# Kernel optimization log

Measured on AMD Instinct MI355X. Metric: run time of the kernel, lower is better.

The kernel has to match this reference:

```python
"""Hybrid decoder layer with parallel head groups (Hymba-style integration).

One trunk layer:
  h  = x
  hn = RMSNorm(h)
  z  = hn @ W_in, columns partitioned into head groups:
       [conv GLU value (512) | conv GLU gate (512) | q (512) | k (512) | v (512)]
  conv group  (8 channel groups x 64): GLU -> causal depthwise conv (width 31)
              -> LayerNorm over channels -> swish
  attn group  (8 heads x 64): partial rotary (first 16 dims, theta 5e5) on q,k,
              MoBA block-sparse causal attention (blocks of 256, top-min(3,#past)
              past blocks gathered + own block with causal mask)
  h = h + concat(conv_out, attn_out) @ W_out
  h = h + SwiGLU(RMSNorm(h))
  h = h + sigmoid(RMSNorm(h) @ W_gate) * (p[i] @ W_ple)
  y = RMSNorm_final(h)
Inputs: x (BATCH, SEQ, D_MODEL) f32, p (DEPTH, BATCH, SEQ, 256) f32,
positions (BATCH, SEQ) int32, per-layer weights stacked on a leading DEPTH axis.
Output: (BATCH, SEQ, D_MODEL).
"""
import jax, jax.numpy as jnp
from jax import lax

D_MODEL = 1024
BATCH = 8
SEQ = 2048
DEPTH = 1

CONV_CH = 512
ATTN_HEADS = 8
HEAD_DIM = 64
ATTN_WIDTH = ATTN_HEADS * HEAD_DIM
MIX_WIDTH = CONV_CH + ATTN_WIDTH
IN_WIDTH = 2 * CONV_CH + 3 * ATTN_WIDTH
CONV_KERNEL = 31
MOBA_BLOCK = 256
MOBA_TOPK = 3
QUERY_CHUNK = 32
ROPE_THETA = 500000.0
ROPE_DIM = HEAD_DIM // 4
D_FF = -(-8 * D_MODEL // (3 * 256)) * 256
PLE_DIM = 256
EPS = 1e-6


def rmsnorm(x, g):
    xf = x.astype(jnp.float32)
    y = xf * lax.rsqrt(jnp.mean(xf * xf, axis=-1, keepdims=True) + EPS)
    return (y * g.astype(jnp.float32)).astype(x.dtype)


def layernorm(x, g, b):
    xf = x.astype(jnp.float32)
    mu = jnp.mean(xf, axis=-1, keepdims=True)
    var = jnp.mean(jnp.square(xf - mu), axis=-1, keepdims=True)
    y = (xf - mu) * lax.rsqrt(var + EPS)
    return (y * g.astype(jnp.float32) + b.astype(jnp.float32)).astype(x.dtype)


def rope_tables(positions, dtype):
    inv_freq = ROPE_THETA ** (-jnp.arange(0, ROPE_DIM, 2, dtype=jnp.float32) / ROPE_DIM)
    ang = positions.astype(jnp.float32)[..., None] * inv_freq
    return jnp.cos(ang)[:, None].astype(dtype), jnp.sin(ang)[:, None].astype(dtype)


def apply_partial_rope(x, cos, sin):
    half = ROPE_DIM // 2
    x1, x2, rest = x[..., :half], x[..., half:ROPE_DIM], x[..., ROPE_DIM:]
    return jnp.concatenate([x1 * cos - x2 * sin, x2 * cos + x1 * sin, rest], axis=-1)


def conv_mixer(a, g, w_dw, b_dw, ln_g, ln_b):
    u = a * jax.nn.sigmoid(g)
    c = u.shape[-1]
    u = lax.conv_general_dilated(
        u, w_dw.astype(u.dtype)[:, None, :], window_strides=(1,),
        padding=[(CONV_KERNEL - 1, 0)], dimension_numbers=("NWC", "WIO", "NWC"),
        feature_group_count=c) + b_dw.astype(u.dtype)
    return jax.nn.silu(layernorm(u, ln_g, ln_b))


def moba_attention(q, k, v):
    B, H, S, Dh = q.shape
    nb = -(-S // MOBA_BLOCK)
    s_pad = nb * MOBA_BLOCK
    topk = min(MOBA_TOPK, nb)
    pad = ((0, 0), (0, 0), (0, s_pad - S), (0, 0))
    kp = jnp.pad(k, pad)
    vp = jnp.pad(v, pad)
    k_blk = kp.reshape(B, H, nb, MOBA_BLOCK, Dh)
    v_blk = vp.reshape(B, H, nb, MOBA_BLOCK, Dh)
    k_mean = jnp.mean(k_blk.astype(jnp.float32), axis=3)
    scale = Dh ** -0.5
    n_chunks = S // QUERY_CHUNK
    q_chunks = q.reshape(B, H, n_chunks, QUERY_CHUNK, Dh).transpose(2, 0, 1, 3, 4)
    b_idx = jnp.arange(B)[:, None, None, None]
    h_idx = jnp.arange(H)[None, :, None, None]
    neg = jnp.finfo(jnp.float32).min

    def one_chunk(args):
        qc, c = args
        q_start = c * QUERY_CHUNK
        own = q_start // MOBA_BLOCK
        q_pos = q_start + jnp.arange(QUERY_CHUNK)
        gate = jnp.einsum('bhqd,bhnd->bhqn', qc.astype(jnp.float32), k_mean)
        gate = jnp.where(jnp.arange(nb) < own, gate, neg)
        _, sel = lax.top_k(gate, topk)
        slot_valid = jnp.arange(topk) < own
        k_sel = k_blk[b_idx, h_idx, sel]
        v_sel = v_blk[b_idx, h_idx, sel]
        s_sel = jnp.einsum('bhqd,bhqtkd->bhqtk', qc, k_sel).astype(jnp.float32) * scale
        s_sel = jnp.where(slot_valid[:, None], s_sel, neg)
        s_sel = s_sel.reshape(B, H, QUERY_CHUNK, topk * MOBA_BLOCK)
        k_own = lax.dynamic_slice_in_dim(kp, own * MOBA_BLOCK, MOBA_BLOCK, axis=2)
        v_own = lax.dynamic_slice_in_dim(vp, own * MOBA_BLOCK, MOBA_BLOCK, axis=2)
        s_own = jnp.einsum('bhqd,bhkd->bhqk', qc, k_own).astype(jnp.float32) * scale
        k_pos = own * MOBA_BLOCK + jnp.arange(MOBA_BLOCK)
        s_own = jnp.where(k_pos[None, :] <= q_pos[:, None], s_own, neg)
        probs = jax.nn.softmax(jnp.concatenate([s_sel, s_own], axis=-1), axis=-1)
        p_sel = probs[..., :topk * MOBA_BLOCK].reshape(B, H, QUERY_CHUNK, topk, MOBA_BLOCK)
        p_own = probs[..., topk * MOBA_BLOCK:]
        return (jnp.einsum('bhqtk,bhqtkd->bhqd', p_sel.astype(v.dtype), v_sel)
                + jnp.einsum('bhqk,bhkd->bhqd', p_own.astype(v.dtype), v_own))

    out = lax.map(one_chunk, (q_chunks, jnp.arange(n_chunks)))
    return out.transpose(1, 2, 0, 3, 4).reshape(B, H, S, Dh)


def setup_inputs(seed: int = 0) -> dict:
    key = jax.random.key(seed)
    ks = jax.random.split(key, 20)
    f32 = jnp.float32
    nrm = lambda k, shape, s: jax.random.normal(k, shape, f32) * s
    gain = lambda k, shape: 1.0 + 0.05 * jax.random.normal(k, shape, f32)
    return {
        "x": jax.random.normal(ks[0], (BATCH, SEQ, D_MODEL), f32),
        "p": jax.random.normal(ks[1], (DEPTH, BATCH, SEQ, PLE_DIM), f32),
        "positions": jnp.broadcast_to(jnp.arange(SEQ, dtype=jnp.int32), (BATCH, SEQ)),
        "norm_mix_g": gain(ks[2], (DEPTH, D_MODEL)),
        "w_in": nrm(ks[3], (DEPTH, D_MODEL, IN_WIDTH), D_MODEL ** -0.5),
        "conv_w": nrm(ks[4], (DEPTH, CONV_KERNEL, CONV_CH), CONV_KERNEL ** -0.5),
        "conv_b": nrm(ks[5], (DEPTH, CONV_CH), 0.02),
        "conv_ln_g": gain(ks[6], (DEPTH, CONV_CH)),
        "conv_ln_b": nrm(ks[7], (DEPTH, CONV_CH), 0.02),
        "w_out": nrm(ks[8], (DEPTH, MIX_WIDTH, D_MODEL), MIX_WIDTH ** -0.5),
        "norm_ffn_g": gain(ks[9], (DEPTH, D_MODEL)),
        "w_ffn_up": nrm(ks[10], (DEPTH, D_MODEL, 2 * D_FF), D_MODEL ** -0.5),
        "w_ffn_down": nrm(ks[11], (DEPTH, D_FF, D_MODEL), D_FF ** -0.5),
        "norm_ple_g": gain(ks[12], (DEPTH, D_MODEL)),
        "w_ple_gate": nrm(ks[13], (DEPTH, D_MODEL, D_MODEL), D_MODEL ** -0.5),
        "w_ple_proj": nrm(ks[14], (DEPTH, PLE_DIM, D_MODEL), PLE_DIM ** -0.5),
        "final_norm_g": gain(ks[15], (D_MODEL,)),
    }


def reference(x, p, positions, norm_mix_g, w_in, conv_w, conv_b, conv_ln_g, conv_ln_b,
              w_out, norm_ffn_g, w_ffn_up, w_ffn_down, norm_ple_g, w_ple_gate,
              w_ple_proj, final_norm_g):
    B, S, _ = x.shape
    cos, sin = rope_tables(positions, x.dtype)
    splits = [CONV_CH, 2 * CONV_CH, 2 * CONV_CH + ATTN_WIDTH, 2 * CONV_CH + 2 * ATTN_WIDTH]
    to_heads = lambda t: t.reshape(B, S, ATTN_HEADS, HEAD_DIM).transpose(0, 2, 1, 3)
    h = x
    for i in range(DEPTH):
        hn = rmsnorm(h, norm_mix_g[i])
        z = hn @ w_in[i]
        a, g, q, k, v = jnp.split(z, splits, axis=-1)
        conv_out = conv_mixer(a, g, conv_w[i], conv_b[i], conv_ln_g[i], conv_ln_b[i])
        q = apply_partial_rope(to_heads(q), cos, sin)
        k = apply_partial_rope(to_heads(k), cos, sin)
        attn = moba_attention(q, k, to_heads(v))
        attn = attn.transpose(0, 2, 1, 3).reshape(B, S, ATTN_WIDTH)
        h = h + jnp.concatenate([conv_out, attn], axis=-1) @ w_out[i]
        hn = rmsnorm(h, norm_ffn_g[i])
        gt, up = jnp.split(hn @ w_ffn_up[i], 2, axis=-1)
        h = h + (jax.nn.silu(gt) * up) @ w_ffn_down[i]
        gate = jax.nn.sigmoid(rmsnorm(h, norm_ple_g[i]) @ w_ple_gate[i])
        h = h + gate * (p[i].astype(h.dtype) @ w_ple_proj[i])
    return rmsnorm(h, final_norm_g)
```

## Files before the change

### kernel.hip

```cpp
#include <hip/hip_runtime.h>
#include <hip/hip_cooperative_groups.h>
#include <cstdio>
#include <cstdint>
#include <cmath>
namespace cg = cooperative_groups;
#ifndef MK_MULTI_LAUNCH
#define MK_ONE_LAUNCH 1
#endif

#define LAS __attribute__((address_space(3)))
#define GAS __attribute__((address_space(1)))
typedef _Float16 f16_t;
typedef _Float16 f16x8 __attribute__((ext_vector_type(8)));
typedef _Float16 f16x4 __attribute__((ext_vector_type(4)));
typedef _Float16 f16x2 __attribute__((ext_vector_type(2)));
typedef float f32x2 __attribute__((ext_vector_type(2)));
typedef float f32x4 __attribute__((ext_vector_type(4)));
typedef float f32x16 __attribute__((ext_vector_type(16)));
typedef unsigned u32x4 __attribute__((ext_vector_type(4)));
typedef unsigned u32x2 __attribute__((ext_vector_type(2)));

constexpr int BATCH = 8, SEQ = 2048, D = 1024, M = BATCH * SEQ;
constexpr int CONV_CH = 512, NHEAD = 8, HD = 64, AW = 512, INW = 2560, DFF = 2816, PLE = 256, CONVK = 31, MOBA = 256, NBLK = SEQ / MOBA;
constexpr float EPS = 1e-6f;
// ... 108 lines not shown
        } else {
            const int ct = (u.pn - 8) * 256;
#pragma unroll
            for (int ai = 0; ai < 2; ++ai)
#pragma unroll
                for (int m = 0; m < 4; ++m) {
                    const int row = row0 + ai * HALF + m * 16;
#pragma unroll
                    for (int bj = 0; bj < 2; ++bj) {
                        const f32x4 v0 = acc[ai][bj][m][0], v1 = acc[ai][bj][m][1];
                        u32x4 w; w.x = pkh(v0[0], v0[1]); w.y = pkh(v0[2], v0[3]); w.z = pkh(v1[0], v1[1]); w.w = pkh(v1[2], v1[3]);
                        *(u32x4*)(Vb + (size_t)row * AW + ct + bj * HALF + cw) = w;
                    }
                }
        }
    }
};
struct EpiF16 {
    static constexpr bool PERM = true, AFTER_DRAIN = false;
    f16_t* O; int ldc;
    __device__ __forceinline__ void operator()(const f32x4 (&acc)[2][2][4][2], const Unit& u, int wr, int wc, int fr_, int fq_) const {
        int t_ = threadIdx.x; asm volatile("" : "+v"(t_)); const int fr = t_ & 15, fq = (t_ >> 4) & 3;
        const int row0 = u.pm * BM + wr * 64 + fr; const int col0 = u.pn * BM + wc * 32 + 8 * fq;
#pragma unroll
        for (int ai = 0; ai < 2; ++ai)
#pragma unroll
            for (int m = 0; m < 4; ++m) { f16_t* rowp = O + (size_t)(row0 + ai * HALF + m * 16) * ldc + col0;
#pragma unroll
                for (int bj = 0; bj < 2; ++bj) { const f32x4 v0 = acc[ai][bj][m][0], v1 = acc[ai][bj][m][1];
                    u32x4 w; w.x = pkh(v0[0], v0[1]); w.y = pkh(v0[2], v0[3]); w.z = pkh(v1[0], v1[1]); w.w = pkh(v1[2], v1[3]);
                    *(u32x4*)(rowp + bj * HALF) = w; } }
    }
};
struct EpiRes {
    static constexpr bool PERM = false, AFTER_DRAIN = false;
    const float* base; float* out; f16_t* An; float* rowss;
    __device__ __forceinline__ void operator()(const f32x4 (&acc)[2][2][4][2], const Unit& u, int wr, int wc, int fr_, int fq_) const {
        int t_ = threadIdx.x; asm volatile("" : "+v"(t_)); const int fr = t_ & 15, fq = (t_ >> 4) & 3;
        const int col0 = u.pn * BM + wc * 32 + 4 * fq;
#pragma unroll
        for (int ai = 0; ai < 2; ++ai)
#pragma unroll
            for (int m = 0; m < 4; ++m) {
                const int r = u.pm * BM + ai * HALF + wr * 64 + m * 16 + fr; const size_t off = (size_t)r * D + col0;
                float ss = 0.f;
#pragma unroll
                for (int bj = 0; bj < 2; ++bj)
#pragma unroll
                    for (int n = 0; n < 2; ++n) {
                        const f32x4 bs = *(const f32x4*)(base + off + bj * HALF + n * 16);
                        const f32x4 o = bs + acc[ai][bj][m][n];
                        *(f32x4*)(out + off + bj * HALF + n * 16) = o;
                        ss += (o[0] * o[0] + o[1] * o[1]) + (o[2] * o[2] + o[3] * o[3]);
                        u32x2 w; w.x = pkh(o[0], o[1]); w.y = pkh(o[2], o[3]);
                        *(u32x2*)(An + off + bj * HALF + n * 16) = w;
                    }
                ss += __shfl_xor(ss, 16); ss += __shfl_xor(ss, 32);
                if (fq == 0) atomicAdd(rowss + r, ss);
            }
    }
};
struct EpiUp {
    static constexpr bool PERM = true, AFTER_DRAIN = false;
    f16_t* Hd; const float* rowss;
    __device__ __forceinline__ void operator()(const f32x4 (&acc)[2][2][4][2], const Unit& u, int wr, int wc, int fr_, int fq_) const {
        int t_ = threadIdx.x; asm volatile("" : "+v"(t_)); const int fr = t_ & 15, fq = (t_ >> 4) & 3;
        const int row0 = u.pm * BM + wr * 64 + fr; const int col0 = u.pn * HALF + wc * 32 + 8 * fq;
#pragma unroll
        for (int ai = 0; ai < 2; ++ai)
#pragma unroll
            for (int m = 0; m < 4; ++m) {
                const int row = row0 + ai * HALF + m * 16;
                const float rs = 1.0f / sqrtf(rowss[row] * (1.0f / D) + EPS);
                float h[8];
#pragma unroll
                for (int n = 0; n < 2; ++n)
#pragma unroll
                    for (int e = 0; e < 4; ++e) { const float g = acc[ai][0][m][n][e] * rs, up = acc[ai][1][m][n][e] * rs; h[4 * n + e] = g * sigmoidf_(g) * up; }
                u32x4 w; w.x = pkh(h[0], h[1]); w.y = pkh(h[2], h[3]); w.z = pkh(h[4], h[5]); w.w = pkh(h[6], h[7]);
                *(u32x4*)(Hd + (size_t)row * DFF + col0) = w;
            }
    }
};
struct EpiGate {
    static constexpr bool PERM = false, AFTER_DRAIN = false;
    const float* base; float* out; const f16_t* PP; const float* rowss_in; float* rowss_out;
    __device__ __forceinline__ void operator()(const f32x4 (&acc)[2][2][4][2], const Unit& u, int wr, int wc, int fr_, int fq_) const {
        int t_ = threadIdx.x; asm volatile("" : "+v"(t_)); const int fr = t_ & 15, fq = (t_ >> 4) & 3;
        const int col0 = u.pn * BM + wc * 32 + 4 * fq;
#pragma unroll
        for (int ai = 0; ai < 2; ++ai)
#pragma unroll
            for (int m = 0; m < 4; ++m) {
                const int r = u.pm * BM + ai * HALF + wr * 64 + m * 16 + fr; const size_t off = (size_t)r * D + col0;
                const float rs = 1.0f / sqrtf(rowss_in[r] * (1.0f / D) + EPS);
                float ss = 0.f;
#pragma unroll
                for (int bj = 0; bj < 2; ++bj)
#pragma unroll
                    for (int n = 0; n < 2; ++n) {
                        const f32x4 bs = *(const f32x4*)(base + off + bj * HALF + n * 16);
                        const f16x4 pp = *(const f16x4*)(PP + off + bj * HALF + n * 16);
                        const f32x4 a = acc[ai][bj][m][n] * rs;
                        f32x4 o;
#pragma unroll
                        for (int e = 0; e < 4; ++e) o[e] = bs[e] + sigmoidf_(a[e]) * (float)pp[e];
                        *(f32x4*)(out + off + bj * HALF + n * 16) = o;
                        ss += (o[0] * o[0] + o[1] * o[1]) + (o[2] * o[2] + o[3] * o[3]);
                    }
                ss += __shfl_xor(ss, 16); ss += __shfl_xor(ss, 32);
                if (fq == 0) atomicAdd(rowss_out + r, ss);
            }
    }
};

template <class Epi, class Sched, bool ALIGN_EPI = false, bool SP2 = false>
__device__ __forceinline__ void gemm_phase(LAS unsigned char* lds, const Gemm g, const Sched& S, const Epi& E) {
    const int tid = threadIdx.x, wid = __builtin_amdgcn_readfirstlane(tid >> 6), lane = tid & 63, wr = wid >> 2, wc = wid & 3, fr = lane & 15, fq = lane >> 4;
    const int K = g.K, nt = K / BK;
    unsigned voffA[2], voffB[2];
#pragma unroll
    for (int i = 0; i < 2; ++i) { int R, C; stage_rc(tid * 16 + i * 8192, R, C); const int Rb = Epi::PERM ? ((R & ~31) + perm32(R & 31)) : R;
        voffA[i] = (unsigned)(R * K + C) * 2u; voffB[i] = (unsigned)(Rb * K + C) * 2u; }
    const size_t kstep = (size_t)(BK * 2);
    const size_t hstep = (size_t)HALF * K * 2;
    const size_t tstep = 2 * hstep;
    const unsigned ldsw = (unsigned)wid * 1024u;
    const unsigned ldsb = (unsigned)(uintptr_t)lds;
    const int aoff = lds_byte(wr * 64 + fr, fq * 8), boff = lds_byte(wc * 32 + fr, fq * 8);
#define PG8_SA(b, h) (((b) * 2 + (h)) * HTB)
#define PG8_SB(b, h) ((4 + (b) * 2 + (h)) * HTB)
#define PG8_STAGE(bufoff, gbase, voff) do { _Pragma("unroll") for (int _i = 0; _i < 2; ++_i) \
        glds16s((voff)[_i], (const void*)(gbase), (unsigned)__builtin_amdgcn_readfirstlane(ldsb + (unsigned)(bufoff) + ldsw + _i * 8192u)); } while (0)
#define PG8_LDA(dst, b, h) do { _Pragma("unroll") for (int m = 0; m < 4; ++m) _Pragma("unroll") for (int k = 0; k < 2; ++k) dst[m][k] = *(const LAS f16x8*)(lds + PG8_SA(b, h) + aoff + m * 2048 + k * 1024); } while (0)
#define PG8_LDB(dst, b, h) do { _Pragma("unroll") for (int n = 0; n < 2; ++n) _Pragma("unroll") for (int k = 0; k < 2; ++k) dst[n][k] = *(const LAS f16x8*)(lds + PG8_SB(b, h) + boff + n * 2048 + k * 1024); } while (0)
#define PG8_MMA(ai, bj, At, Bt) do { __builtin_amdgcn_s_setprio(1); _Pragma("unroll") for (int m = 0; m < 4; ++m) _Pragma("unroll") for (int n = 0; n < 2; ++n) _Pragma("unroll") for (int k = 0; k < 2; ++k) \
        acc[ai][bj][m][n] = __builtin_amdgcn_mfma_f32_16x16x32_f16(Bt[n][k], At[m][k], acc[ai][bj][m][n], 0, 0, 0); __builtin_amdgcn_s_setprio(0); } while (0)
#define PG8_WAIT_V(n) asm volatile("s_waitcnt vmcnt(" #n ")" ::: "memory")
#define PG8_WAIT_L(n) asm volatile("s_waitcnt lgkmcnt(" #n ")" ::: "memory")
#define PG8_BAR __builtin_amdgcn_s_barrier()
#define PG8_SCHED __builtin_amdgcn_sched_barrier(0)
    Unit cur, nxt; int ui = 0;
// ... 312 lines not shown
#undef STEP
#undef ENDW
#undef MF16
    { auto rr = __builtin_amdgcn_permlane32_swap(__float_as_uint(l_reg), __float_as_uint(l_reg), false, false); l_reg = __uint_as_float(rr[0]) + __uint_as_float(rr[1]); }
    if (hi == 0) wsf[32 + r32] = l_reg; asm volatile("s_waitcnt lgkmcnt(0)" ::: "memory");
    float rli[16];
#pragma unroll
    for (int r = 0; r < 16; ++r) rli[r] = __builtin_amdgcn_rcpf(wsf[32 + crow(r, hi)]);
    f16_t* Ow = O + (rowbase + q0 + wid * QBLK) * QP + h * HD;
    { f16_t* stg = (f16_t*)(shm + LDS_OST) + wid * 2048;
#pragma unroll
      for (int r = 0; r < 16; ++r) { const int orow = crow(r, hi);
#pragma unroll
        for (int d0 = 0; d0 < 2; ++d0) stg[orow * 64 + d0 * 32 + r32] = (f16_t)(o[d0][r] * rli[r]); }
      asm volatile("s_waitcnt lgkmcnt(0)" ::: "memory");
#pragma unroll
      for (int i = 0; i < 4; ++i) { const int row = i * 8 + (lane >> 3), ch = lane & 7; const u32x4 v = *(const u32x4*)(stg + row * 64 + ch * 8); *(u32x4*)(Ow + (long)row * QP + ch * 8) = v; } }
    asm volatile("s_waitcnt lgkmcnt(0)\n\ts_barrier" ::: "memory");
#undef DMA_K
#undef DMA_V
#undef CMASK
#undef START
#undef RESC
#undef ROT
}
#undef SBAR
#undef WAIT_BAR
}

constexpr int NWAVES = 8;
constexpr size_t MiB = 1u << 20;
constexpr size_t WS_CTL = 0, CTL_ZERO_BYTES = 1 * MiB;
constexpr size_t WS_WIN = 1 * MiB, WS_WOUT = 6 * MiB, WS_WUP = 8 * MiB, WS_WDN = 19 * MiB, WS_WPG = 25 * MiB, WS_WPP = 27 * MiB;
constexpr size_t WS_ROPE = 28 * MiB;
constexpr size_t WS_XN = 29 * MiB;
constexpr size_t WS_PP = 61 * MiB;
constexpr size_t WS_HID = 93 * MiB;
constexpr size_t WS_P16 = 93 * MiB, WS_U = 101 * MiB, WS_K = 117 * MiB, WS_V = 133 * MiB, WS_MIX = 149 * MiB, WS_END = 181 * MiB;
constexpr size_t WS_DUMMY = 181 * MiB;
static_assert(WS_HID + (size_t)M * DFF * 2 <= WS_END && WS_MIX + (size_t)M * D * 2 <= WS_END, "ws map");
constexpr size_t CTL_BAR = 16384;
constexpr size_t CTL_KMS = 64 * 1024;
constexpr size_t CTL_RSS1 = 256 * 1024, CTL_RSS2 = 320 * 1024, CTL_RSS3 = 384 * 1024;
constexpr int RING_OFF = 0, RING_BYTES = 131072;
constexpr int LDSCTL_OFF = RING_BYTES, MISC_OFF = LDSCTL_OFF + 320;
constexpr int LDS_BYTES = 147456;
static_assert(attn_body::LDS_BYTES <= RING_BYTES, "attention LDS");


#define XB_TMO      128
#define XB_XCNT(j)  (256  + 64 * (j))
#define XB_XSUB(j)  (1280 + 64 * (j))
#define XB_XGEN(j)  (2304 + 64 * (j))
#define XB_TOP      3328
#define XB_TOPGEN   3392
#define XCD_BAR_WORDS 3456
#define XB_SPIN_CAP (1u << 18)
__device__ __forceinline__ unsigned xb_ld(unsigned* p)              { return __hip_atomic_load(p, __ATOMIC_RELAXED, __HIP_MEMORY_SCOPE_AGENT); }
__device__ __forceinline__ unsigned xb_add(unsigned* p, unsigned v) { return __hip_atomic_fetch_add(p, v, __ATOMIC_RELAXED, __HIP_MEMORY_SCOPE_AGENT); }
__device__ __forceinline__ unsigned xb_xcc_id() { return (unsigned)__builtin_amdgcn_s_getreg((3 << 11) | 20) & 0xFu; }
#define XB_SPIN(cond, bar) do { unsigned _sp = 0; while (cond) { __builtin_amdgcn_s_sleep(1); \
    if ((++_sp & 255u) == 0u) { if (xb_ld(&(bar)[XB_TMO])) break; if (_sp > XB_SPIN_CAP) { atomicAdd(&(bar)[XB_TMO], 1u); break; } } } } while (0)
struct XcdBarrier { unsigned* bar; unsigned x; volatile LAS unsigned* st; };
__device__ __forceinline__ XcdBarrier xcd_barrier_post(unsigned* bar, volatile LAS unsigned* st) {
    XcdBarrier b; b.bar = bar; b.x = xb_xcc_id(); b.st = st;
    if (threadIdx.x == 0) (void)xb_add(&bar[XB_XCNT(b.x)], 1u);
// ... 61 lines not shown
    asm volatile("s_waitcnt lgkmcnt(0)" ::: "memory");
}
__device__ __forceinline__ int glu_row(int n, int half) { const int s = n >= half ? 1 : 0; const int j = n - s * half; return 256 * (j >> 7) + 128 * s + (j & 127); }

__device__ __forceinline__ void sincos_d(double a, float& sn, float& cs) {
    const double q = __builtin_rint(a * 0.63661977236758134308);
    double r = __builtin_fma(-q, 1.57079632679489655800e+00, a); r = __builtin_fma(-q, 6.12323399573676603587e-17, r);
    const double r2 = r * r;
    double s = -7.6471637318198164759e-13; s = s * r2 + 1.6059043836821614599e-10; s = s * r2 - 2.5052108385441718775e-08; s = s * r2 + 2.7557319223985890653e-06;
    s = s * r2 - 1.9841269841269841270e-04; s = s * r2 + 8.3333333333333333333e-03; s = s * r2 - 1.6666666666666666667e-01; s = s * r2 * r + r;
    double c = 4.7794773323873852974e-14; c = c * r2 - 1.1470745597729724714e-11; c = c * r2 + 2.0876756987868098979e-09; c = c * r2 - 2.7557319223985890653e-07;
    c = c * r2 + 2.4801587301587301587e-05; c = c * r2 - 1.3888888888888888889e-03; c = c * r2 + 4.1666666666666666667e-02; c = c * r2 - 0.5; c = c * r2 + 1.0;
    const int qi = (int)(long long)q & 3;
    const double ss = (qi == 0) ? s : (qi == 1) ? c : (qi == 2) ? -s : -c;
    const double cc = (qi == 0) ? c : (qi == 1) ? -s : (qi == 2) ? -c : s;
    sn = (float)ss; cs = (float)cc;
}

__global__ void __launch_bounds__(NWAVES * 64, 2) fwd_kernel(Args args) {
    extern __shared__ __attribute__((aligned(16))) unsigned char lds_raw[];
    LAS unsigned char* lds = (LAS unsigned char*)lds_raw;
    const int tid = threadIdx.x, wave = __builtin_amdgcn_readfirstlane(tid >> 6);
    const int G = gridDim.x, bx = blockIdx.x;
    const int vcu = (G % 8 == 0) ? (bx % 8) * (G / 8) + bx / 8 : bx;
    unsigned char* ws = args.ws;
    const float* x = (const float*)args.in[0]; const float* p = (const float*)args.in[1]; const int* positions = (const int*)args.in[2];
    const float* norm_mix_g = (const float*)args.in[3]; const float* w_in = (const float*)args.in[4]; const float* conv_w = (const float*)args.in[5];
    const float* conv_b = (const float*)args.in[6]; const float* conv_ln_g = (const float*)args.in[7]; const float* conv_ln_b = (const float*)args.in[8];
    const float* w_out = (const float*)args.in[9]; const float* norm_ffn_g = (const float*)args.in[10]; const float* w_ffn_up = (const float*)args.in[11];
    const float* w_ffn_down = (const float*)args.in[12]; const float* norm_ple_g = (const float*)args.in[13]; const float* w_ple_gate = (const float*)args.in[14];
    const float* w_ple_proj = (const float*)args.in[15]; const float* final_norm_g = (const float*)args.in[16];
    float* out = args.out;
    f16_t* Win_t = (f16_t*)(ws + WS_WIN); f16_t* Wout_t = (f16_t*)(ws + WS_WOUT); f16_t* Wup_t = (f16_t*)(ws + WS_WUP); f16_t* Wdn_t = (f16_t*)(ws + WS_WDN);
    f16_t* Wpg_t = (f16_t*)(ws + WS_WPG); f16_t* Wpp_t = (f16_t*)(ws + WS_WPP);
    float* ropec = (float*)(ws + WS_ROPE); float* ropes = (float*)(ws + WS_ROPE + 512 * 1024);
    f16_t* XN = (f16_t*)(ws + WS_XN); f16_t* PP = (f16_t*)(ws + WS_PP); f16_t* HID = (f16_t*)(ws + WS_HID);
    f16_t* P16 = (f16_t*)(ws + WS_P16); f16_t* Ub = (f16_t*)(ws + WS_U); f16_t* Kb = (f16_t*)(ws + WS_K); f16_t* Vb = (f16_t*)(ws + WS_V); f16_t* MIX = (f16_t*)(ws + WS_MIX);
    float* kms = (float*)(ws + WS_CTL + CTL_KMS); float* rss1 = (float*)(ws + WS_CTL + CTL_RSS1); float* rss2 = (float*)(ws + WS_CTL + CTL_RSS2); float* rss3 = (float*)(ws + WS_CTL + CTL_RSS3);

    for (int u = tid; u < (LDS_BYTES - LDSCTL_OFF) / 4; u += NWAVES * 64) ((LAS unsigned*)(lds + LDSCTL_OFF))[u] = 0u;
    __syncthreads();
    XcdBarrier bar; bar.bar = (unsigned*)(ws + WS_CTL + CTL_BAR); bar.x = 0; bar.st = nullptr;
    if (args.ph_hi - args.ph_lo > 1) bar = xcd_barrier_post((unsigned*)(ws + WS_CTL + CTL_BAR), (volatile LAS unsigned*)(lds + MISC_OFF) + 8);
    const int lo = args.ph_lo, hi = args.ph_hi;
#ifndef PHASES
#define PHASES 0xFF
#endif
#define IN(k) ((((PHASES) >> (k)) & 1) && lo <= (k) && (k) < hi)
#define SEAM(k) do { if (IN(k) && IN((k) + 1)) { xcd_barrier(bar); } } while (0)
    const bool dry = args.dry != 0;
    float* dmy_out = (float*)(ws + WS_DUMMY); float* dmy_rss = (float*)(ws + WS_DUMMY + 64 * MiB); f16_t* dmy_mix = (f16_t*)(ws + WS_DUMMY);
    const int gw = vcu * NWAVES + wave, NGW = G * NWAVES;

    if (IN(0)) {
        const int lane = tid & 63;
        LAS float* scr = (LAS float*)(lds + RING_OFF + wave * 16384);
        constexpr int I_IN = (D / 64) * (INW / 32), I_OUT = (D / 64) * (D / 32), I_UP = (D / 64) * (2 * DFF / 32), I_DN = (DFF / 64) * (D / 32), I_PG = I_OUT, I_PP = (PLE / 64) * (D / 32);
        constexpr int NITEMS = I_IN + I_OUT + I_UP + I_DN + I_PG + I_PP;
        for (int it = gw; it < NITEMS; it += NGW) {
            int r = it;
            if (r < I_IN) { const int nblk = INW / 32, kb = r / nblk, nb = r % nblk, n0 = 32 * nb; const int drow = n0 < 2 * CONV_CH ? glu_row(n0, CONV_CH) : n0;
                p0_transpose_item(w_in, D, INW, Win_t, norm_mix_g, scr, 64 * kb, n0, drow, lane); continue; } r -= I_IN;
            if (r < I_OUT) { const int nblk = D / 32, kb = r / nblk, nb = r % nblk; p0_transpose_item(w_out, D, D, Wout_t, nullptr, scr, 64 * kb, 32 * nb, 32 * nb, lane); continue; } r -= I_OUT;
            if (r < I_UP) { const int nblk = 2 * DFF / 32, kb = r / nblk, nb = r % nblk, n0 = 32 * nb; p0_transpose_item(w_ffn_up, D, 2 * DFF, Wup_t, norm_ffn_g, scr, 64 * kb, n0, glu_row(n0, DFF), lane); continue; } r -= I_UP;
            if (r < I_DN) { const int nblk = D / 32, kb = r / nblk, nb = r % nblk; p0_transpose_item(w_ffn_down, DFF, D, Wdn_t, nullptr, scr, 64 * kb, 32 * nb, 32 * nb, lane); continue; } r -= I_DN;
            if (r < I_PG) { const int nblk = D / 32, kb = r / nblk, nb = r % nblk; p0_transpose_item(w_ple_gate, D, D, Wpg_t, norm_ple_g, scr, 64 * kb, 32 * nb, 32 * nb, lane); continue; } r -= I_PG;
            { const int nblk = D / 32, kb = r / nblk, nb = r % nblk; p0_transpose_item(w_ple_proj, PLE, D, Wpp_t, nullptr, scr, 64 * kb, 32 * nb, 32 * nb, lane); }
        }
        for (int m = gw; m < M; m += NGW) {
            const f32x4* xr = (const f32x4*)(x + (size_t)m * D) + lane;
            f32x4 v[4]; float s2 = 0.f;
#pragma unroll
            for (int j = 0; j < 4; ++j) { v[j] = xr[64 * j]; s2 += (v[j][0] * v[j][0] + v[j][1] * v[j][1]) + (v[j][2] * v[j][2] + v[j][3] * v[j][3]); }
            const float rstd = 1.0f / sqrtf(wave_sum(s2) * (1.0f / D) + EPS);
            u32x2* o8 = (u32x2*)(XN + (size_t)m * D) + lane;
#pragma unroll
            for (int j = 0; j < 4; ++j) { u32x2 w; w.x = pkh(v[j][0] * rstd, v[j][1] * rstd); w.y = pkh(v[j][2] * rstd, v[j][3] * rstd); o8[64 * j] = w; }
        }
        for (size_t i = (size_t)(vcu * 512 + tid); i < (size_t)M * PLE / 8; i += (size_t)G * 512) {
            const f32x4 a = *((const f32x4*)p + 2 * i), b = *((const f32x4*)p + 2 * i + 1);
            u32x4 w; w.x = pkh(a[0], a[1]); w.y = pkh(a[2], a[3]); w.z = pkh(b[0], b[1]); w.w = pkh(b[2], b[3]);
            *((u32x4*)P16 + i) = w;
        }
        for (int i = vcu * 512 + tid; i < M * 8; i += G * 512) {
            const int m = i >> 3, f = i & 7;
            const float invf = (f == 0) ? 1.0f : (f == 1) ? 0.1939227432012558f : (f == 2) ? 0.03760603070259094f : (f == 3) ? 0.007292664609849453f : (f == 4) ? 0.0014142135623842478f
                             : (f == 5) ? 0.00027424818836152554f : (f == 6) ? 5.318296098266728e-05f : 1.0313386155758053e-05f;
            const float ang = (float)positions[m] * invf;
            float sn, cs; sincos_d((double)ang, sn, cs);
            ropec[i] = cs; ropes[i] = sn;
        }
    }
    SEAM(0);

    if (IN(1)) {
        { pg8::Gemm g{XN, Win_t, M, INW, D}; pg8::StaticOrder S; S.init(M, INW, G, bx);
          pg8::EpiIn E{Ub, MIX, Kb, Vb, ropec, ropes, kms};
          pg8::gemm_phase<pg8::EpiIn, pg8::StaticOrder, true, true>(lds + RING_OFF, g, S, E); }
        { pg8::Gemm g{P16, Wpp_t, M, D, PLE};
          pg8::StaticOrder S; if (G == 256) S.init(M, D, 128, bx & 127); else S.init(M, D, G, bx);
          pg8::EpiF16 E{PP, D};
          if (G != 256 || bx >= 128) pg8::gemm_phase<pg8::EpiF16, pg8::StaticOrder, true, true>(lds + RING_OFF, g, S, E); }
    }
    SEAM(1);

    if (IN(2)) {
#ifndef NO_ATTN
        const int nattn = BATCH * NHEAD * 4;
        for (int v = vcu; v < nattn; v += G) {
            const int bh = v >> 2, s = v & 3;
            for (int i = 0; i < 2; ++i) {
                const int qb = i == 0 ? 7 - s : s;
                unsigned sel = 0xFFFFFFFFu;
                if (qb > 3) sel = attn_body::moba_select(bh / NHEAD, bh % NHEAD, qb, MIX + AW, kms);
                asm volatile("" : "+v"(sel) :: "memory"); __builtin_amdgcn_sched_barrier(0);
                attn_body::attn_unit<8>(bh / NHEAD, bh % NHEAD, qb, MIX + AW, Kb, Vb, (dry ? dmy_mix : MIX) + AW, sel, (char*)lds_raw);
            }
        }
#endif
#ifndef NO_CONV
        {
            LAS f16_t* ut = (LAS f16_t*)(lds + RING_OFF);
            LAS f16_t* wt = (LAS f16_t*)(lds + RING_OFF + 95 * 1024);
            __syncthreads();
            for (int i = tid; i < 32 * CONV_CH; i += 512) wt[i] = (i < CONVK * CONV_CH) ? (f16_t)conv_w[i] : (f16_t)0.f;
            ut[94 * CONV_CH + tid] = (f16_t)0.f;
            const int lane = tid & 63; const int c0 = lane * 8;
            for (int cu = vcu; cu < M / 64; cu += G) {
                const int t0 = cu * 64; const int tb = t0 & (SEQ - 1);
                __syncthreads();
                for (int i = tid; i < 94 * 64; i += 512) {
                    const int rr = i >> 6, ch = i & 63; const int tok = t0 - 30 + rr;
                    u32x4 v = {0u, 0u, 0u, 0u};
                    if (tb - 30 + rr >= 0) v = *(const u32x4*)(Ub + (size_t)tok * CONV_CH + ch * 8);
                    *(LAS u32x4*)(ut + rr * CONV_CH + ch * 8) = v;
                }
                __syncthreads();
                float acc[8][8];
#pragma unroll
                for (int i = 0; i < 8; ++i)
#pragma unroll
                    for (int e = 0; e < 8; ++e) acc[i][e] = 0.f;
                const LAS f16_t* ub = ut + (wave * 8) * CONV_CH + c0;
                const LAS f16_t* wb = wt + c0;
                f16x8 win[15];
#pragma unroll
                for (int i = 0; i < 7; ++i) win[8 + i] = *(const LAS f16x8*)(ub + i * CONV_CH);
#pragma unroll 1
                for (int jj = 0; jj < 32; jj += 8) {
#pragma unroll
                    for (int i = 0; i < 7; ++i) win[i] = win[8 + i];
#pragma unroll
                    for (int i = 0; i < 8; ++i) win[7 + i] = *(const LAS f16x8*)(ub + (jj + 7 + i) * CONV_CH);
#pragma unroll
                    for (int dj = 0; dj < 8; ++dj) {
                        const f16x8 wj = *(const LAS f16x8*)(wb + (jj + dj) * CONV_CH);
#pragma unroll
                        for (int i = 0; i < 8; ++i)
#pragma unroll
                            for (int e = 0; e < 8; ++e) acc[i][e] += (float)wj[e] * (float)win[dj + i][e];
                    }
                }
                float gam[8], bet[8], cb[8];
#pragma unroll
                for (int e = 0; e < 8; ++e) { gam[e] = conv_ln_g[c0 + e]; bet[e] = conv_ln_b[c0 + e]; cb[e] = conv_b[c0 + e]; }
#pragma unroll
                for (int i = 0; i < 8; ++i) {
                    float s = 0.f;
#pragma unroll
                    for (int e = 0; e < 8; ++e) { acc[i][e] += cb[e]; s += acc[i][e]; }
                    const float mu = wave_sum(s) * (1.0f / CONV_CH);
                    float q = 0.f;
#pragma unroll
                    for (int e = 0; e < 8; ++e) { const float d = acc[i][e] - mu; q += d * d; }
                    const float rstd = 1.0f / sqrtf(wave_sum(q) * (1.0f / CONV_CH) + EPS);
                    float y[8];
#pragma unroll
                    for (int e = 0; e < 8; ++e) { const float z = (acc[i][e] - mu) * rstd * gam[e] + bet[e]; y[e] = z * sigmoidf_(z); }
                    u32x4 w; w.x = pkh(y[0], y[1]); w.y = pkh(y[2], y[3]); w.z = pkh(y[4], y[5]); w.w = pkh(y[6], y[7]);
                    *(u32x4*)(MIX + (size_t)(t0 + wave * 8 + i) * D + c0) = w;
                }
            }
            __syncthreads();
        }
#endif
    }
    SEAM(2);

    if (IN(3)) {
        pg8::Gemm g{MIX, Wout_t, M, D, D}; pg8::StaticOrder S; S.init(M, D, G, bx);
        pg8::EpiRes E{x, dry ? dmy_out : out, XN, dry ? dmy_rss : rss1};
        pg8::gemm_phase<pg8::EpiRes, pg8::StaticOrder, true, true>(lds + RING_OFF, g, S, E);
    }
    SEAM(3);

    if (IN(4)) {
        pg8::Gemm g{XN, Wup_t, M, 2 * DFF, D}; pg8::StaticOrder S; S.init(M, 2 * DFF, G, bx);
        pg8::EpiUp E{HID, rss1};
        pg8::gemm_phase<pg8::EpiUp, pg8::StaticOrder, true, true>(lds + RING_OFF, g, S, E);
    }
    SEAM(4);

    if (IN(5)) {
        pg8::Gemm g{HID, Wdn_t, M, D, DFF}; pg8::StaticOrder S; S.init(M, D, G, bx);
        pg8::EpiRes E{out, dry ? dmy_out : out, XN, dry ? dmy_rss : rss2};
        pg8::gemm_phase<pg8::EpiRes, pg8::StaticOrder, true, true>(lds + RING_OFF, g, S, E);
    }
    SEAM(5);

    if (IN(6)) {
        pg8::Gemm g{XN, Wpg_t, M, D, D}; pg8::StaticOrder S; S.init(M, D, G, bx);
        pg8::EpiGate E{out, dry ? dmy_out : out, PP, rss2, dry ? dmy_rss : rss3};
        pg8::gemm_phase<pg8::EpiGate, pg8::StaticOrder, true, true>(lds + RING_OFF, g, S, E);
    }
    SEAM(6);

    if (IN(7)) {
        int t7_ = threadIdx.x; asm volatile("" : "+v"(t7_)); const int lane = t7_ & 63;
        f32x4 gv[4];
#pragma unroll
        for (int j = 0; j < 4; ++j) gv[j] = *((const f32x4*)final_norm_g + lane + 64 * j);
        for (int m = gw; m < M; m += NGW) {
            const float rs = 1.0f / sqrtf(rss3[m] * (1.0f / D) + EPS);
            const f32x4* xr = (const f32x4*)(out + (size_t)m * D) + lane; f32x4* yr = (f32x4*)((dry ? dmy_out : out) + (size_t)m * D) + lane;
#pragma unroll
            for (int j = 0; j < 4; ++j) { f32x4 v = xr[64 * j]; v = v * rs * gv[j]; yr[64 * j] = v; }
        }
    }
#undef IN
#undef SEAM
}

extern "C" void kernel_launch(void* const* d_in, const int* in_sizes, int n_in, void* d_out, int out_size, void* d_ws, size_t ws_size, hipStream_t stream) {
    static int grid = 0;
    if (grid == 0) {
        if (n_in != 17 || out_size != M * D || ws_size < WS_END + 65 * MiB) { fprintf(stderr, "kernel_launch: unexpected shapes (n_in %d, out %d, ws %zu)\n", n_in, out_size, ws_size); grid = -1; return; }
        int dev = 0, cus = 0, per_cu = 0;
        if (hipGetDevice(&dev) != hipSuccess || hipDeviceGetAttribute(&cus, hipDeviceAttributeMultiprocessorCount, dev) != hipSuccess) { grid = -1; return; }
        if (hipFuncSetAttribute((const void*)fwd_kernel, hipFuncAttributeMaxDynamicSharedMemorySize, LDS_BYTES) != hipSuccess) { fprintf(stderr, "kernel_launch: hipFuncSetAttribute failed\n"); grid = -1; return; }
        if (hipOccupancyMaxActiveBlocksPerMultiprocessor(&per_cu, (const void*)fwd_kernel, NWAVES * 64, LDS_BYTES) != hipSuccess || per_cu < 1) { fprintf(stderr, "kernel_launch: occupancy query says %d\n", per_cu); per_cu = 1; }
        (void)hipGetLastError();
        grid = cus;
    }
    if (grid < 0) return;
    (void)hipMemsetAsync((char*)d_ws + WS_CTL, 0, CTL_ZERO_BYTES, stream);
// ... 24 lines not shown
```

Baseline: 743.8 us.

## Keep residual stream in fp16, vectorize weight prep, batch conv and P loads

The residual epilogues no longer write the fp32 residual to out. They keep the f16 copy in XN as the base for later phases, and use a permuted layout so each lane handles 8 contiguous columns with 128-bit accesses. Phase 0 weight transposes now go straight through registers instead of LDS scratch, conv weights are pre-converted to fp16 once, and the x-norm, P conversion and conv tile loads are batched for more memory-level parallelism. The aim is to cut fp32 global traffic and LDS staging overhead. The cost is that the intermediate residual is rounded to fp16 before the FFN and gate residual adds, which lowers accuracy.

```diff
diff --git a/kernel.hip b/kernel.hip
--- a/kernel.hip
+++ b/kernel.hip
@@ -164,12 +164,12 @@
                     *(u32x4*)(rowp + bj * HALF) = w; } }
     }
 };
-struct EpiRes {
-    static constexpr bool PERM = false, AFTER_DRAIN = false;
-    const float* base; float* out; f16_t* An; float* rowss;
+template <bool BASE16> struct EpiRes {
+    static constexpr bool PERM = true, AFTER_DRAIN = false;
+    const void* base; f16_t* An; float* rowss;
     __device__ __forceinline__ void operator()(const f32x4 (&acc)[2][2][4][2], const Unit& u, int wr, int wc, int fr_, int fq_) const {
         int t_ = threadIdx.x; asm volatile("" : "+v"(t_)); const int fr = t_ & 15, fq = (t_ >> 4) & 3;
-        const int col0 = u.pn * BM + wc * 32 + 4 * fq;
+        const int col0 = u.pn * BM + wc * 32 + 8 * fq;
 #pragma unroll
         for (int ai = 0; ai < 2; ++ai)
 #pragma unroll
@@ -177,16 +177,16 @@
                 const int r = u.pm * BM + ai * HALF + wr * 64 + m * 16 + fr; const size_t off = (size_t)r * D + col0;
                 float ss = 0.f;
 #pragma unroll
-                for (int bj = 0; bj < 2; ++bj)
-#pragma unroll
-                    for (int n = 0; n < 2; ++n) {
-                        const f32x4 bs = *(const f32x4*)(base + off + bj * HALF + n * 16);
-                        const f32x4 o = bs + acc[ai][bj][m][n];
-                        *(f32x4*)(out + off + bj * HALF + n * 16) = o;
-                        ss += (o[0] * o[0] + o[1] * o[1]) + (o[2] * o[2] + o[3] * o[3]);
-                        u32x2 w; w.x = pkh(o[0], o[1]); w.y = pkh(o[2], o[3]);
-                        *(u32x2*)(An + off + bj * HALF + n * 16) = w;
-                    }
+                for (int bj = 0; bj < 2; ++bj) {
+                    f32x4 b0, b1;
+                    if (BASE16) { const f16x8 hb = *(const f16x8*)((const f16_t*)base + off + bj * HALF);
+                        b0 = (f32x4){(float)hb[0], (float)hb[1], (float)hb[2], (float)hb[3]}; b1 = (f32x4){(float)hb[4], (float)hb[5], (float)hb[6], (float)hb[7]}; }
+                    else { b0 = *(const f32x4*)((const float*)base + off + bj * HALF); b1 = *(const f32x4*)((const float*)base + off + bj * HALF + 4); }
+                    const f32x4 o0 = b0 + acc[ai][bj][m][0], o1 = b1 + acc[ai][bj][m][1];
+                    ss += (o0[0] * o0[0] + o0[1] * o0[1]) + (o0[2] * o0[2] + o0[3] * o0[3]) + (o1[0] * o1[0] + o1[1] * o1[1]) + (o1[2] * o1[2] + o1[3] * o1[3]);
+                    u32x4 w; w.x = pkh(o0[0], o0[1]); w.y = pkh(o0[2], o0[3]); w.z = pkh(o1[0], o1[1]); w.w = pkh(o1[2], o1[3]);
+                    *(u32x4*)(An + off + bj * HALF) = w;
+                }
                 ss += __shfl_xor(ss, 16); ss += __shfl_xor(ss, 32);
                 if (fq == 0) atomicAdd(rowss + r, ss);
             }
@@ -215,11 +215,11 @@
     }
 };
 struct EpiGate {
-    static constexpr bool PERM = false, AFTER_DRAIN = false;
-    const float* base; float* out; const f16_t* PP; const float* rowss_in; float* rowss_out;
+    static constexpr bool PERM = true, AFTER_DRAIN = false;
+    const f16_t* base; float* out; const f16_t* PP; const float* rowss_in; float* rowss_out;
     __device__ __forceinline__ void operator()(const f32x4 (&acc)[2][2][4][2], const Unit& u, int wr, int wc, int fr_, int fq_) const {
         int t_ = threadIdx.x; asm volatile("" : "+v"(t_)); const int fr = t_ & 15, fq = (t_ >> 4) & 3;
-        const int col0 = u.pn * BM + wc * 32 + 4 * fq;
+        const int col0 = u.pn * BM + wc * 32 + 8 * fq;
 #pragma unroll
         for (int ai = 0; ai < 2; ++ai)
 #pragma unroll
@@ -228,18 +228,16 @@
                 const float rs = 1.0f / sqrtf(rowss_in[r] * (1.0f / D) + EPS);
                 float ss = 0.f;
 #pragma unroll
-                for (int bj = 0; bj < 2; ++bj)
-#pragma unroll
-                    for (int n = 0; n < 2; ++n) {
-                        const f32x4 bs = *(const f32x4*)(base + off + bj * HALF + n * 16);
-                        const f16x4 pp = *(const f16x4*)(PP + off + bj * HALF + n * 16);
-                        const f32x4 a = acc[ai][bj][m][n] * rs;
-                        f32x4 o;
-#pragma unroll
-                        for (int e = 0; e < 4; ++e) o[e] = bs[e] + sigmoidf_(a[e]) * (float)pp[e];
-                        *(f32x4*)(out + off + bj * HALF + n * 16) = o;
-                        ss += (o[0] * o[0] + o[1] * o[1]) + (o[2] * o[2] + o[3] * o[3]);
-                    }
+                for (int bj = 0; bj < 2; ++bj) {
+                    const f16x8 hb = *(const f16x8*)(base + off + bj * HALF);
+                    const f16x8 pp = *(const f16x8*)(PP + off + bj * HALF);
+                    const f32x4 a0 = acc[ai][bj][m][0] * rs, a1 = acc[ai][bj][m][1] * rs;
+                    f32x4 o0, o1;
+#pragma unroll
+                    for (int e = 0; e < 4; ++e) { o0[e] = (float)hb[e] + sigmoidf_(a0[e]) * (float)pp[e]; o1[e] = (float)hb[4 + e] + sigmoidf_(a1[e]) * (float)pp[4 + e]; }
+                    *(f32x4*)(out + off + bj * HALF) = o0; *(f32x4*)(out + off + bj * HALF + 4) = o1;
+                    ss += (o0[0] * o0[0] + o0[1] * o0[1]) + (o0[2] * o0[2] + o0[3] * o0[3]) + (o1[0] * o1[0] + o1[1] * o1[1]) + (o1[2] * o1[2] + o1[3] * o1[3]);
+                }
                 ss += __shfl_xor(ss, 16); ss += __shfl_xor(ss, 32);
                 if (fq == 0) atomicAdd(rowss_out + r, ss);
             }
@@ -618,6 +616,7 @@
 constexpr size_t MiB = 1u << 20;
 constexpr size_t WS_CTL = 0, CTL_ZERO_BYTES = 1 * MiB;
 constexpr size_t WS_WIN = 1 * MiB, WS_WOUT = 6 * MiB, WS_WUP = 8 * MiB, WS_WDN = 19 * MiB, WS_WPG = 25 * MiB, WS_WPP = 27 * MiB;
+constexpr size_t WS_CW = 27 * MiB + 512 * 1024;
 constexpr size_t WS_ROPE = 28 * MiB;
 constexpr size_t WS_XN = 29 * MiB;
 constexpr size_t WS_PP = 61 * MiB;
@@ -745,7 +744,7 @@
     const float* w_ple_proj = (const float*)args.in[15]; const float* final_norm_g = (const float*)args.in[16];
     float* out = args.out;
     f16_t* Win_t = (f16_t*)(ws + WS_WIN); f16_t* Wout_t = (f16_t*)(ws + WS_WOUT); f16_t* Wup_t = (f16_t*)(ws + WS_WUP); f16_t* Wdn_t = (f16_t*)(ws + WS_WDN);
-    f16_t* Wpg_t = (f16_t*)(ws + WS_WPG); f16_t* Wpp_t = (f16_t*)(ws + WS_WPP);
+    f16_t* Wpg_t = (f16_t*)(ws + WS_WPG); f16_t* Wpp_t = (f16_t*)(ws + WS_WPP); f16_t* CW16 = (f16_t*)(ws + WS_CW);
     float* ropec = (float*)(ws + WS_ROPE); float* ropes = (float*)(ws + WS_ROPE + 512 * 1024);
     f16_t* XN = (f16_t*)(ws + WS_XN); f16_t* PP = (f16_t*)(ws + WS_PP); f16_t* HID = (f16_t*)(ws + WS_HID);
     f16_t* P16 = (f16_t*)(ws + WS_P16); f16_t* Ub = (f16_t*)(ws + WS_U); f16_t* Kb = (f16_t*)(ws + WS_K); f16_t* Vb = (f16_t*)(ws + WS_V); f16_t* MIX = (f16_t*)(ws + WS_MIX);
@@ -767,34 +766,58 @@
 
     if (IN(0)) {
         const int lane = tid & 63;
-        LAS float* scr = (LAS float*)(lds + RING_OFF + wave * 16384);
-        constexpr int I_IN = (D / 64) * (INW / 32), I_OUT = (D / 64) * (D / 32), I_UP = (D / 64) * (2 * DFF / 32), I_DN = (DFF / 64) * (D / 32), I_PG = I_OUT, I_PP = (PLE / 64) * (D / 32);
+        constexpr int I_IN = (D / 8) * (INW / 256), I_OUT = (D / 8) * (D / 256), I_UP = (D / 8) * (2 * DFF / 256), I_DN = (DFF / 8) * (D / 256), I_PG = I_OUT, I_PP = (PLE / 8) * (D / 256);
         constexpr int NITEMS = I_IN + I_OUT + I_UP + I_DN + I_PG + I_PP;
         for (int it = gw; it < NITEMS; it += NGW) {
-            int r = it;
-            if (r < I_IN) { const int nblk = INW / 32, kb = r / nblk, nb = r % nblk, n0 = 32 * nb; const int drow = n0 < 2 * CONV_CH ? glu_row(n0, CONV_CH) : n0;
-                p0_transpose_item(w_in, D, INW, Win_t, norm_mix_g, scr, 64 * kb, n0, drow, lane); continue; } r -= I_IN;
-            if (r < I_OUT) { const int nblk = D / 32, kb = r / nblk, nb = r % nblk; p0_transpose_item(w_out, D, D, Wout_t, nullptr, scr, 64 * kb, 32 * nb, 32 * nb, lane); continue; } r -= I_OUT;
-            if (r < I_UP) { const int nblk = 2 * DFF / 32, kb = r / nblk, nb = r % nblk, n0 = 32 * nb; p0_transpose_item(w_ffn_up, D, 2 * DFF, Wup_t, norm_ffn_g, scr, 64 * kb, n0, glu_row(n0, DFF), lane); continue; } r -= I_UP;
-            if (r < I_DN) { const int nblk = D / 32, kb = r / nblk, nb = r % nblk; p0_transpose_item(w_ffn_down, DFF, D, Wdn_t, nullptr, scr, 64 * kb, 32 * nb, 32 * nb, lane); continue; } r -= I_DN;
-            if (r < I_PG) { const int nblk = D / 32, kb = r / nblk, nb = r % nblk; p0_transpose_item(w_ple_gate, D, D, Wpg_t, norm_ple_g, scr, 64 * kb, 32 * nb, 32 * nb, lane); continue; } r -= I_PG;
-            { const int nblk = D / 32, kb = r / nblk, nb = r % nblk; p0_transpose_item(w_ple_proj, PLE, D, Wpp_t, nullptr, scr, 64 * kb, 32 * nb, 32 * nb, lane); }
+            int r = it; const float* W; f16_t* WT; const float* gain; int K_, N_, half;
+            if (r < I_IN) { W = w_in; WT = Win_t; gain = norm_mix_g; K_ = D; N_ = INW; half = CONV_CH; }
+            else if ((r -= I_IN) < I_OUT) { W = w_out; WT = Wout_t; gain = nullptr; K_ = D; N_ = D; half = 0; }
+            else if ((r -= I_OUT) < I_UP) { W = w_ffn_up; WT = Wup_t; gain = norm_ffn_g; K_ = D; N_ = 2 * DFF; half = DFF; }
+            else if ((r -= I_UP) < I_DN) { W = w_ffn_down; WT = Wdn_t; gain = nullptr; K_ = DFF; N_ = D; half = 0; }
+            else if ((r -= I_DN) < I_PG) { W = w_ple_gate; WT = Wpg_t; gain = norm_ple_g; K_ = D; N_ = D; half = 0; }
+            else { r -= I_PG; W = w_ple_proj; WT = Wpp_t; gain = nullptr; K_ = PLE; N_ = D; half = 0; }
+            const int nkb = K_ / 8, nb = r / nkb, kb = r % nkb, k0 = 8 * kb, n = 256 * nb + 4 * lane;
+            f32x4 v[8];
+#pragma unroll
+            for (int j = 0; j < 8; ++j) v[j] = *(const f32x4*)(W + (size_t)(k0 + j) * N_ + n);
+            if (gain) {
+#pragma unroll
+                for (int j = 0; j < 8; ++j) v[j] = v[j] * gain[k0 + j];
+            }
+            const int drow = (half && n < 2 * half) ? glu_row(n, half) : n;
+#pragma unroll
+            for (int e = 0; e < 4; ++e) { u32x4 o; o.x = pkh(v[0][e], v[1][e]); o.y = pkh(v[2][e], v[3][e]); o.z = pkh(v[4][e], v[5][e]); o.w = pkh(v[6][e], v[7][e]);
+                *(u32x4*)(WT + (size_t)(drow + e) * K_ + k0) = o; }
         }
-        for (int m = gw; m < M; m += NGW) {
+        for (int i = vcu * 512 + tid; i < 32 * CONV_CH; i += G * 512) CW16[i] = (i < CONVK * CONV_CH) ? (f16_t)conv_w[i] : (f16_t)0.f;
+        for (int m = 2 * gw; m < M; m += 2 * NGW) {
             const f32x4* xr = (const f32x4*)(x + (size_t)m * D) + lane;
-            f32x4 v[4]; float s2 = 0.f;
-#pragma unroll
-            for (int j = 0; j < 4; ++j) { v[j] = xr[64 * j]; s2 += (v[j][0] * v[j][0] + v[j][1] * v[j][1]) + (v[j][2] * v[j][2] + v[j][3] * v[j][3]); }
-            const float rstd = 1.0f / sqrtf(wave_sum(s2) * (1.0f / D) + EPS);
-            u32x2* o8 = (u32x2*)(XN + (size_t)m * D) + lane;
-#pragma unroll
-            for (int j = 0; j < 4; ++j) { u32x2 w; w.x = pkh(v[j][0] * rstd, v[j][1] * rstd); w.y = pkh(v[j][2] * rstd, v[j][3] * rstd); o8[64 * j] = w; }
+            f32x4 v[2][4]; float s2[2] = {0.f, 0.f};
+#pragma unroll
+            for (int q = 0; q < 2; ++q)
+#pragma unroll
+                for (int j = 0; j < 4; ++j) v[q][j] = xr[q * (D / 4) + 64 * j];
+#pragma unroll
+            for (int q = 0; q < 2; ++q)
+#pragma unroll
+                for (int j = 0; j < 4; ++j) s2[q] += (v[q][j][0] * v[q][j][0] + v[q][j][1] * v[q][j][1]) + (v[q][j][2] * v[q][j][2] + v[q][j][3] * v[q][j][3]);
+#pragma unroll
+            for (int q = 0; q < 2; ++q) {
+                const float rstd = 1.0f / sqrtf(wave_sum(s2[q]) * (1.0f / D) + EPS);
+                u32x2* o8 = (u32x2*)(XN + (size_t)(m + q) * D) + lane;
+#pragma unroll
+                for (int j = 0; j < 4; ++j) { u32x2 w; w.x = pkh(v[q][j][0] * rstd, v[q][j][1] * rstd); w.y = pkh(v[q][j][2] * rstd, v[q][j][3] * rstd); o8[64 * j] = w; }
+            }
         }
-        for (size_t i = (size_t)(vcu * 512 + tid); i < (size_t)M * PLE / 8; i += (size_t)G * 512) {
-            const f32x4 a = *((const f32x4*)p + 2 * i), b = *((const f32x4*)p + 2 * i + 1);
-            u32x4 w; w.x = pkh(a[0], a[1]); w.y = pkh(a[2], a[3]); w.z = pkh(b[0], b[1]); w.w = pkh(b[2], b[3]);
-            *((u32x4*)P16 + i) = w;
-        }
+        { const size_t n8 = (size_t)M * PLE / 8, stride = (size_t)G * 512;
+          for (size_t i = (size_t)(vcu * 512 + tid); i < n8; i += 4 * stride) {
+            f32x4 a[4], b[4];
+#pragma unroll
+            for (int q = 0; q < 4; ++q) { const size_t ii = (i + q * stride < n8) ? i + q * stride : n8 - 1; a[q] = *((const f32x4*)p + 2 * ii); b[q] = *((const f32x4*)p + 2 * ii + 1); }
+#pragma unroll
+            for (int q = 0; q < 4; ++q) if (i + q * stride < n8) { u32x4 w; w.x = pkh(a[q][0], a[q][1]); w.y = pkh(a[q][2], a[q][3]); w.z = pkh(b[q][0], b[q][1]); w.w = pkh(b[q][2], b[q][3]);
+                *((u32x4*)P16 + i + q * stride) = w; }
+          } }
         for (int i = vcu * 512 + tid; i < M * 8; i += G * 512) {
             const int m = i >> 3, f = i & 7;
             const float invf = (f == 0) ? 1.0f : (f == 1) ? 0.1939227432012558f : (f == 2) ? 0.03760603070259094f : (f == 3) ? 0.007292664609849453f : (f == 4) ? 0.0014142135623842478f
@@ -818,7 +841,11 @@
     SEAM(1);
 
     if (IN(2)) {
+#ifndef PROBE_P2_PART
+#define PROBE_P2_PART 0
+#endif
 #ifndef NO_ATTN
+        if (!(dry && PROBE_P2_PART == 2)) {
         const int nattn = BATCH * NHEAD * 4;
         for (int v = vcu; v < nattn; v += G) {
             const int bh = v >> 2, s = v & 3;
@@ -830,24 +857,32 @@
                 attn_body::attn_unit<8>(bh / NHEAD, bh % NHEAD, qb, MIX + AW, Kb, Vb, (dry ? dmy_mix : MIX) + AW, sel, (char*)lds_raw);
             }
         }
+        }
 #endif
 #ifndef NO_CONV
+        if (!(dry && PROBE_P2_PART == 1))
         {
             LAS f16_t* ut = (LAS f16_t*)(lds + RING_OFF);
             LAS f16_t* wt = (LAS f16_t*)(lds + RING_OFF + 95 * 1024);
             __syncthreads();
-            for (int i = tid; i < 32 * CONV_CH; i += 512) wt[i] = (i < CONVK * CONV_CH) ? (f16_t)conv_w[i] : (f16_t)0.f;
+            { u32x4 wv[4];
+#pragma unroll
+              for (int q = 0; q < 4; ++q) wv[q] = *((const u32x4*)CW16 + tid + 512 * q);
+#pragma unroll
+              for (int q = 0; q < 4; ++q) *((LAS u32x4*)wt + tid + 512 * q) = wv[q]; }
             ut[94 * CONV_CH + tid] = (f16_t)0.f;
             const int lane = tid & 63; const int c0 = lane * 8;
             for (int cu = vcu; cu < M / 64; cu += G) {
                 const int t0 = cu * 64; const int tb = t0 & (SEQ - 1);
                 __syncthreads();
-                for (int i = tid; i < 94 * 64; i += 512) {
-                    const int rr = i >> 6, ch = i & 63; const int tok = t0 - 30 + rr;
-                    u32x4 v = {0u, 0u, 0u, 0u};
-                    if (tb - 30 + rr >= 0) v = *(const u32x4*)(Ub + (size_t)tok * CONV_CH + ch * 8);
-                    *(LAS u32x4*)(ut + rr * CONV_CH + ch * 8) = v;
-                }
+                { u32x4 uv[12];
+#pragma unroll
+                  for (int q = 0; q < 12; ++q) { const int i = tid + 512 * q; const int rr = i >> 6, ch = i & 63;
+                      const bool ok = i < 94 * 64 && tb - 30 + rr >= 0;
+                      const u32x4 ld = *(const u32x4*)(Ub + (ok ? (size_t)(t0 - 30 + rr) * CONV_CH + ch * 8 : (size_t)0));
+                      uv[q] = ok ? ld : (u32x4){0u, 0u, 0u, 0u}; }
+#pragma unroll
+                  for (int q = 0; q < 12; ++q) { const int i = tid + 512 * q; if (i < 94 * 64) *((LAS u32x4*)ut + i) = uv[q]; } }
                 __syncthreads();
                 float acc[8][8];
 #pragma unroll
@@ -902,8 +937,8 @@
 
     if (IN(3)) {
         pg8::Gemm g{MIX, Wout_t, M, D, D}; pg8::StaticOrder S; S.init(M, D, G, bx);
-        pg8::EpiRes E{x, dry ? dmy_out : out, XN, dry ? dmy_rss : rss1};
-        pg8::gemm_phase<pg8::EpiRes, pg8::StaticOrder, true, true>(lds + RING_OFF, g, S, E);
+        pg8::EpiRes<false> E{x, XN, dry ? dmy_rss : rss1};
+        pg8::gemm_phase<pg8::EpiRes<false>, pg8::StaticOrder, true, true>(lds + RING_OFF, g, S, E);
     }
     SEAM(3);
 
@@ -916,14 +951,14 @@
 
     if (IN(5)) {
         pg8::Gemm g{HID, Wdn_t, M, D, DFF}; pg8::StaticOrder S; S.init(M, D, G, bx);
-        pg8::EpiRes E{out, dry ? dmy_out : out, XN, dry ? dmy_rss : rss2};
-        pg8::gemm_phase<pg8::EpiRes, pg8::StaticOrder, true, true>(lds + RING_OFF, g, S, E);
+        pg8::EpiRes<true> E{XN, dry ? (f16_t*)dmy_out : XN, dry ? dmy_rss : rss2};
+        pg8::gemm_phase<pg8::EpiRes<true>, pg8::StaticOrder, true, true>(lds + RING_OFF, g, S, E);
     }
     SEAM(5);
 
     if (IN(6)) {
         pg8::Gemm g{XN, Wpg_t, M, D, D}; pg8::StaticOrder S; S.init(M, D, G, bx);
-        pg8::EpiGate E{out, dry ? dmy_out : out, PP, rss2, dry ? dmy_rss : rss3};
+        pg8::EpiGate E{XN, dry ? dmy_out : out, PP, rss2, dry ? dmy_rss : rss3};
         pg8::gemm_phase<pg8::EpiGate, pg8::StaticOrder, true, true>(lds + RING_OFF, g, S, E);
     }
     SEAM(6);
```

After: 652.8 us. 12.2% less time.
